# Kernel tuning notes

Measured on AMD Instinct MI355X. Metric: run time of the kernel, lower is better.

The kernel has to match this reference:

```python
import math
import jax, jax.numpy as jnp
from jax import lax

D_MODEL = 2048
BATCH = 32
SEQ = 256
DEPTH = 2
DEC_BATCH = 4
DEC_SEQ = 4096
PAST_LEN = 256

GRID_W = 64
Q_BLOCK = 128
ROPE_BASE = 10000.0
NORM_EPS = 1e-6
HEAD_DIM_A = 128
N_HEADS_A = (D_MODEL // 2) // HEAD_DIM_A
N_KV_HEADS_A = 2
N_HEADS_B = 4
DV_B = (D_MODEL // 4) // N_HEADS_B
DK_B = DV_B // 2
N_FOURIER_GROUPS = 4
FOURIER_GROUP_DIM = (D_MODEL // 4) // N_FOURIER_GROUPS
D_FF = 256 * ((8 * D_MODEL // 3 + 255) // 256)
N_MOD = 6
COLS_QA = N_HEADS_A * HEAD_DIM_A
COLS_KVA = N_KV_HEADS_A * HEAD_DIM_A
COLS_QKB = N_HEADS_B * 2 * DK_B
COLS_VB = N_HEADS_B * DV_B
COLS_C = N_FOURIER_GROUPS * FOURIER_GROUP_DIM
D_IN = COLS_QA + 2 * COLS_KVA + 2 * COLS_QKB + COLS_VB + COLS_C
MIX_OUT = COLS_QA + COLS_VB + COLS_C
SPLIT_AT = (COLS_QA,
            COLS_QA + COLS_KVA,
            COLS_QA + 2 * COLS_KVA,
            COLS_QA + 2 * COLS_KVA + COLS_QKB,
            COLS_QA + 2 * COLS_KVA + 2 * COLS_QKB,
            COLS_QA + 2 * COLS_KVA + 2 * COLS_QKB + COLS_VB)


def rms_norm(x, g):
    xf = x.astype(jnp.float32)
    y = xf * lax.rsqrt(jnp.mean(xf * xf, axis=-1, keepdims=True) + NORM_EPS)
    return (y * g.astype(jnp.float32)).astype(x.dtype)


def axial_rope_tables(n, head_dim):
    rows = n // GRID_W
    t_row = jnp.repeat(jnp.arange(rows, dtype=jnp.float32), GRID_W)
    t_col = jnp.tile(jnp.arange(GRID_W, dtype=jnp.float32), rows)
    axis_dim = head_dim // 2
    inv = jnp.power(ROPE_BASE, -jnp.arange(0, axis_dim, 2, dtype=jnp.float32) / axis_dim)
    ar = t_row[:, None] * inv[None, :]
    ac = t_col[:, None] * inv[None, :]
    ang = jnp.concatenate([ar, ar, ac, ac], axis=-1)
    return jnp.cos(ang), jnp.sin(ang)


def apply_rope(x, cos, sin):
    xf = x.astype(jnp.float32)
    a, b, c, d = jnp.split(xf, 4, axis=-1)
    rot = jnp.concatenate([-b, a, -d, c], axis=-1)
    return (xf * cos[None, :, None, :] + rot * sin[None, :, None, :]).astype(x.dtype)


def sweep_query_blocks(fn, *qs):
    b, n = qs[0].shape[:2]
    nb = n // Q_BLOCK
    blocks = tuple(jnp.moveaxis(q.reshape(b, nb, Q_BLOCK, *q.shape[2:]), 1, 0) for q in qs)
    out = lax.map(lambda args: fn(*args), blocks)
    return jnp.moveaxis(out, 0, 1).reshape(b, n, *out.shape[3:])


def gqa_attention(q, k, v):
    b = q.shape[0]
    grp = N_HEADS_A // N_KV_HEADS_A
    scale = HEAD_DIM_A ** -0.5

    def block(qb):
        qb = qb.reshape(b, Q_BLOCK, N_KV_HEADS_A, grp, HEAD_DIM_A)
        s = jnp.einsum('bqkgd,bmkd->bkgqm', qb, k).astype(jnp.float32) * scale
        pr = jax.nn.softmax(s, axis=-1).astype(v.dtype)
        o = jnp.einsum('bkgqm,bmkd->bqkgd', pr, v)
        return o.reshape(b, Q_BLOCK, N_HEADS_A * HEAD_DIM_A)

    return sweep_query_blocks(block, q)


def diff_attention(q1, q2, k1, k2, v, lam):
    scale = DK_B ** -0.5

    def block(q1b, q2b):
        s1 = jnp.einsum('bqhd,bmhd->bhqm', q1b, k1).astype(jnp.float32) * scale
        s2 = jnp.einsum('bqhd,bmhd->bhqm', q2b, k2).astype(jnp.float32) * scale
        w = jax.nn.softmax(s1, axis=-1) - lam * jax.nn.softmax(s2, axis=-1)
        return jnp.einsum('bhqm,bmhd->bqhd', w.astype(v.dtype), v)

    return sweep_query_blocks(block, q1, q2)


def fourier_mix(f):
    b, n = f.shape[:2]
    z = jnp.fft.fft2(f.astype(jnp.float32), axes=(1, 3), norm='ortho').real
    return z.astype(f.dtype).reshape(b, n, N_FOURIER_GROUPS * FOURIER_GROUP_DIM)


def conv_ffn(h, w_gate, w_up, conv_w, conv_b, w_down):
    g = h @ w_gate
    gp = jnp.pad(g, ((0, 0), (1, 1), (0, 0)))
    g = gp[:, :-2] * conv_w[0] + gp[:, 1:-1] * conv_w[1] + gp[:, 2:] * conv_w[2] + conv_b
    return (jax.nn.silu(g) * (h @ w_up)) @ w_down


def token_mix(h, p, l, rope_a, rope_b, ctx):
    b, n = h.shape[:2]
    u = h @ p['w_in'][l]
    qa, ka, va, qb, kb, vb, f = jnp.split(u, SPLIT_AT, axis=-1)
    qa = rms_norm(qa.reshape(b, n, N_HEADS_A, HEAD_DIM_A), p['attn_q_norm_g'][l])
    ka = rms_norm(ka.reshape(b, n, N_KV_HEADS_A, HEAD_DIM_A), p['attn_k_norm_g'][l])
    va = va.reshape(b, n, N_KV_HEADS_A, HEAD_DIM_A)
    qb = qb.reshape(b, n, 2 * N_HEADS_B, DK_B)
    kb = kb.reshape(b, n, N_HEADS_B, 2 * DK_B)
    vb = vb.reshape(b, n, N_HEADS_B, DV_B)
    if ctx is None:
        new_ctx = (ka, va, kb, vb)
        keys_a, vals_a, keys_b, vals_b = ka, va, kb, vb
    else:
        cos_a, sin_a = rope_a
        cos_b, sin_b = rope_b
        qa = apply_rope(qa, cos_a, sin_a)
        ka = apply_rope(ka, cos_a, sin_a)
        qb = apply_rope(qb, cos_b, sin_b)
        kb = apply_rope(kb.reshape(b, n, 2 * N_HEADS_B, DK_B), cos_b, sin_b).reshape(b, n, N_HEADS_B, 2 * DK_B)
        ck_a, cv_a, ck_b, cv_b = ctx
        keys_a = jnp.concatenate([ck_a, ka], axis=1)
        vals_a = jnp.concatenate([cv_a, va], axis=1)
        keys_b = jnp.concatenate([ck_b, kb], axis=1)
        vals_b = jnp.concatenate([cv_b, vb], axis=1)
        new_ctx = None
    m = keys_b.shape[1]
    att_a = gqa_attention(qa, keys_a, vals_a)
    lam_init = 0.8 - 0.6 * math.exp(-0.3 * l)
    lam = (jnp.exp(jnp.sum(p['diff_lambda_q1'][l].astype(jnp.float32) * p['diff_lambda_k1'][l].astype(jnp.float32)))
           - jnp.exp(jnp.sum(p['diff_lambda_q2'][l].astype(jnp.float32) * p['diff_lambda_k2'][l].astype(jnp.float32)))
           + lam_init)
    qb5 = qb.reshape(b, n, N_HEADS_B, 2, DK_B)
    kb5 = keys_b.reshape(b, m, N_HEADS_B, 2, DK_B)
    att_b = diff_attention(qb5[..., 0, :], qb5[..., 1, :], kb5[..., 0, :], kb5[..., 1, :], vals_b, lam)
    att_b = (rms_norm(att_b, p['diff_subnorm_g'][l]) * (1.0 - lam_init)).reshape(b, n, COLS_VB)
    four = fourier_mix(f.reshape(b, n, N_FOURIER_GROUPS, FOURIER_GROUP_DIM))
    out = jnp.concatenate([att_a, att_b, four], axis=-1) @ p['w_out'][l]
    return out, new_ctx


def trunk_layer(x, cvec, p, l, rope_a, rope_b, ctx):
    mod = (jax.nn.silu(cvec) @ p['w_ada'][l] + p['b_ada'][l]).reshape(cvec.shape[0], N_MOD, D_MODEL)
    sh1, sc1, g1, sh2, sc2, g2 = [mod[:, i, None, :] for i in range(N_MOD)]
    h = rms_norm(x, p['norm1_g'][l]) * (1.0 + sc1) + sh1
    mix, new_ctx = token_mix(h, p, l, rope_a, rope_b, ctx)
    x = x + g1 * mix
    h = rms_norm(x, p['norm2_g'][l]) * (1.0 + sc2) + sh2
    x = x + g2 * conv_ffn(h, p['ffn_w_gate'][l], p['ffn_w_up'][l], p['ffn_conv_w'][l],
                          p['ffn_conv_b'][l], p['ffn_w_down'][l])
    return x, new_ctx


def setup_inputs(seed: int = 0) -> dict:
    key = jax.random.key(seed)
    ks = jax.random.split(key, 32)

    def nrm(k, shape, s=1.0):
        return jax.random.normal(k, shape, jnp.float32) * s

    return {
        'x_prompt': nrm(ks[0], (BATCH, SEQ, D_MODEL)),
        'x_sample': nrm(ks[1], (DEC_BATCH, DEC_SEQ, D_MODEL)),
        'cache_attn_k': nrm(ks[2], (DEC_BATCH, DEPTH, PAST_LEN, N_KV_HEADS_A, HEAD_DIM_A)),
        'cache_attn_v': nrm(ks[3], (DEC_BATCH, DEPTH, PAST_LEN, N_KV_HEADS_A, HEAD_DIM_A)),
        'cache_diff_k': nrm(ks[4], (DEC_BATCH, DEPTH, PAST_LEN, N_HEADS_B, 2 * DK_B)),
        'cache_diff_v': nrm(ks[5], (DEC_BATCH, DEPTH, PAST_LEN, N_HEADS_B, DV_B)),
        'c': nrm(ks[6], (DEC_BATCH, D_MODEL)),
        'c_ctx': nrm(ks[7], (D_MODEL,)),
        'norm1_g': 1.0 + nrm(ks[8], (DEPTH, D_MODEL), 0.02),
        'norm2_g': 1.0 + nrm(ks[9], (DEPTH, D_MODEL), 0.02),
        'w_ada': nrm(ks[10], (DEPTH, D_MODEL, N_MOD * D_MODEL), 0.5 * D_MODEL ** -0.5),
        'b_ada': nrm(ks[11], (DEPTH, N_MOD * D_MODEL), 0.01),
        'w_in': nrm(ks[12], (DEPTH, D_MODEL, D_IN), D_MODEL ** -0.5),
        'attn_q_norm_g': 1.0 + nrm(ks[13], (DEPTH, HEAD_DIM_A), 0.02),
        'attn_k_norm_g': 1.0 + nrm(ks[14], (DEPTH, HEAD_DIM_A), 0.02),
        'diff_lambda_q1': nrm(ks[15], (DEPTH, DK_B), 0.1),
        'diff_lambda_k1': nrm(ks[16], (DEPTH, DK_B), 0.1),
        'diff_lambda_q2': nrm(ks[17], (DEPTH, DK_B), 0.1),
        'diff_lambda_k2': nrm(ks[18], (DEPTH, DK_B), 0.1),
        'diff_subnorm_g': 1.0 + nrm(ks[19], (DEPTH, DV_B), 0.02),
        'w_out': nrm(ks[20], (DEPTH, MIX_OUT, D_MODEL), MIX_OUT ** -0.5),
        'ffn_w_gate': nrm(ks[21], (DEPTH, D_MODEL, D_FF), D_MODEL ** -0.5),
        'ffn_w_up': nrm(ks[22], (DEPTH, D_MODEL, D_FF), D_MODEL ** -0.5),
        'ffn_conv_w': nrm(ks[23], (DEPTH, 3, D_FF), 3 ** -0.5),
        'ffn_conv_b': nrm(ks[24], (DEPTH, D_FF), 0.01),
        'ffn_w_down': nrm(ks[25], (DEPTH, D_FF, D_MODEL), D_FF ** -0.5),
        'final_norm_g': 1.0 + nrm(ks[26], (D_MODEL,), 0.02),
    }


def reference(x_prompt, x_sample, cache_attn_k, cache_attn_v, cache_diff_k, cache_diff_v, c, c_ctx,
              norm1_g, norm2_g, w_ada, b_ada, w_in, attn_q_norm_g, attn_k_norm_g,
              diff_lambda_q1, diff_lambda_k1, diff_lambda_q2, diff_lambda_k2, diff_subnorm_g,
              w_out, ffn_w_gate, ffn_w_up, ffn_conv_w, ffn_conv_b, ffn_w_down, final_norm_g):
    p = dict(norm1_g=norm1_g, norm2_g=norm2_g, w_ada=w_ada, b_ada=b_ada, w_in=w_in,
             attn_q_norm_g=attn_q_norm_g, attn_k_norm_g=attn_k_norm_g,
             diff_lambda_q1=diff_lambda_q1, diff_lambda_k1=diff_lambda_k1,
             diff_lambda_q2=diff_lambda_q2, diff_lambda_k2=diff_lambda_k2,
             diff_subnorm_g=diff_subnorm_g, w_out=w_out, ffn_w_gate=ffn_w_gate,
             ffn_w_up=ffn_w_up, ffn_conv_w=ffn_conv_w, ffn_conv_b=ffn_conv_b, ffn_w_down=ffn_w_down)

    x = x_prompt
    ctx_cond = c_ctx[None, :]
    ka_l, va_l, kb_l, vb_l = [], [], [], []
    for l in range(DEPTH):
        x, (ka, va, kb, vb) = trunk_layer(x, ctx_cond, p, l, None, None, None)
        ka_l.append(ka)
        va_l.append(va)
        kb_l.append(kb)
        vb_l.append(vb)
    y_prompt = rms_norm(x, final_norm_g)
    new_attn_k = jnp.stack(ka_l, axis=1)
    new_attn_v = jnp.stack(va_l, axis=1)
    new_diff_k = jnp.stack(kb_l, axis=1)
    new_diff_v = jnp.stack(vb_l, axis=1)

    n_lat = x_sample.shape[1]
    rope_a = axial_rope_tables(n_lat, HEAD_DIM_A)
    rope_b = axial_rope_tables(n_lat, DK_B)
    x = x_sample
    for l in range(DEPTH):
        ctx = (cache_attn_k[:, l], cache_attn_v[:, l], cache_diff_k[:, l], cache_diff_v[:, l])
        x, _ = trunk_layer(x, c, p, l, rope_a, rope_b, ctx)
    y_sample = rms_norm(x, final_norm_g)

    return (y_prompt, y_sample, new_attn_k, new_attn_v, new_diff_k, new_diff_v)
```

## Files before the change

### kernel.hip

```cpp
#include <hip/hip_runtime.h>
#include <hip/hip_cooperative_groups.h>
#include <cstdio>
#include <cstdint>
namespace cg = cooperative_groups;

#define LAS __attribute__((address_space(3)))
typedef unsigned short bf16_t;
typedef short bf16x8 __attribute__((ext_vector_type(8)));
typedef short s16x4 __attribute__((ext_vector_type(4)));
typedef float f32x4 __attribute__((ext_vector_type(4)));
typedef float f32x16 __attribute__((ext_vector_type(16)));
typedef unsigned u32x4 __attribute__((ext_vector_type(4)));
typedef unsigned u32x2 __attribute__((ext_vector_type(2)));

constexpr int DM = 2048, NCTX = 8192, NLAT = 16384, T = NCTX + NLAT, DFF = 5632, NGU = 2 * DFF, NIN = 4096, DIN = 3584;
constexpr int KVROWS = NCTX + 4 * 4352;
constexpr float EPS = 1e-6f;
constexpr size_t MiB = 1u << 20;
constexpr size_t WS_CTL = 0;
constexpr size_t CTL_BYTES = 1 * MiB;
constexpr size_t WS_SS = 0;
constexpr size_t WS_CNT = 512 * 1024;
constexpr size_t WS_BAR = 512 * 1024 + 65536;
constexpr size_t WS_MOD = 1 * MiB;
// ... 216 lines not shown
                        s += __shfl_xor(s, 16); s += __shfl_xor(s, 32);
                        if (fq == 0) P[((ai * 128 + wr * 64 + m * 16 + fr) * 2 + bj) * 4 + wc] = s; }
            LDS_WAIT(); __builtin_amdgcn_s_barrier(); asm volatile("" ::: "memory");
            const bool isk = (pn == 4);
            const float* gg = (const float*)(w + WS_SMALL) + (isk ? SP_KN : SP_QN) + l * 128;
            const float* rope = (const float*)(w + WS_ROPE);
            bf16_t* QA = (bf16_t*)(w + WS_QA); bf16_t* KA = (bf16_t*)(w + WS_KA); float* oK = opaque(out_) + O_K;
            const int pb = (wc < 2) ? (16 * wc + 4 * fq) : (16 * wc + 4 * fq + 32);
            const f32x4 g0 = *(const f32x4*)(gg + pb), g1 = *(const f32x4*)(gg + pb + 32);
            const int j0 = (16 * wc + 4 * fq) & 31;
#pragma unroll
            for (int ai = 0; ai < 2; ++ai)
#pragma unroll
                for (int m = 0; m < 4; ++m) { const int rt = ai * 128 + wr * 64 + m * 16 + fr, row = pm * 256 + rt;
                    f32x4 cs = (f32x4){1.f, 1.f, 1.f, 1.f}, sn = (f32x4){0.f, 0.f, 0.f, 0.f};
                    if (lat) { const int nt_ = (row - NCTX) & 4095; const int pos = (wc < 2) ? (nt_ >> 6) : (nt_ & 63);
                        cs = *(const f32x4*)(rope + pos * 32 + j0); sn = *(const f32x4*)(rope + 2048 + pos * 32 + j0); }
#pragma unroll
                    for (int bj = 0; bj < 2; ++bj) {
                        const f32x4 pp = *(const LAS f32x4*)(P + (rt * 2 + bj) * 4);
                        const float rh = rsqrtf(((pp[0] + pp[1]) + (pp[2] + pp[3])) * (1.f / 128.f) + EPS);
                        const f32x4 v0 = acc[ai][bj][m][0] * rh * g0, v1 = acc[ai][bj][m][1] * rh * g1;
                        const f32x4 o0 = v0 * cs - v1 * sn, o1 = v1 * cs + v0 * sn;
                        const u32x4 wv = pack8(o0, o1);
                        if (!isk) *(u32x4*)(QA + (size_t)row * 1024 + pn * 256 + bj * 128 + cl) = wv;
                        else { *(u32x4*)(KA + (size_t)kvrow_of(row) * 256 + bj * 128 + cl) = wv;
                            if (!lat) { float* o = oK + ((size_t)((pm * 2 + l) * 256 + rt)) * 256 + bj * 128 + pb; *(f32x4*)o = v0; *(f32x4*)(o + 32) = v1; } }
                    } }
        } else if (pn == 5 || pn == 10 || pn == 11) {
            const bool isa = (pn == 5); const int ld = isa ? 256 : 512; const int cb = isa ? 0 : (pn - 10) * 256;
            bf16_t* dst = (bf16_t*)(w + (isa ? WS_VA : WS_VB)); float* od = opaque(out_) + (isa ? O_V : O_DV);
#pragma unroll
            for (int ai = 0; ai < 2; ++ai)
#pragma unroll
                for (int m = 0; m < 4; ++m) { const int rt = ai * 128 + wr * 64 + m * 16 + fr, row = pm * 256 + rt; const size_t kr = (size_t)kvrow_of(row);
#pragma unroll
                    for (int bj = 0; bj < 2; ++bj) { const f32x4 v0 = acc[ai][bj][m][0], v1 = acc[ai][bj][m][1];
                        *(u32x4*)(dst + kr * ld + cb + bj * 128 + cl) = pack8(v0, v1);
                        if (!lat) { float* o = od + ((size_t)((pm * 2 + l) * 256 + rt)) * ld + cb + bj * 128 + cl; *(f32x4*)o = v0; *(f32x4*)(o + 4) = v1; } } }
        } else if (pn >= 6 && pn <= 9) {
            const bool isk = pn >= 8; const int cb = (pn & 1) * 256;
            const int w1 = wc & 1, pi0 = 16 * w1 + 4 * fq, pb = w1 ? pi0 + 16 : pi0, j0 = pi0 & 15;
            const float* rb = (const float*)(w + WS_ROPE) + 4096;
            bf16_t* QB = (bf16_t*)(w + WS_QB); bf16_t* KB = (bf16_t*)(w + WS_KB); float* oDK = opaque(out_) + O_DK;
#pragma unroll
            for (int ai = 0; ai < 2; ++ai)
#pragma unroll
                for (int m = 0; m < 4; ++m) { const int rt = ai * 128 + wr * 64 + m * 16 + fr, row = pm * 256 + rt;
                    f32x4 cs = (f32x4){1.f, 1.f, 1.f, 1.f}, sn = (f32x4){0.f, 0.f, 0.f, 0.f};
                    if (lat) { const int nt_ = (row - NCTX) & 4095; const int pos = w1 ? (nt_ & 63) : (nt_ >> 6);
                        cs = *(const f32x4*)(rb + pos * 16 + j0); sn = *(const f32x4*)(rb + 1024 + pos * 16 + j0); }
#pragma unroll
                    for (int bj = 0; bj < 2; ++bj) { const f32x4 v0 = acc[ai][bj][m][0], v1 = acc[ai][bj][m][1];
                        const f32x4 o0 = v0 * cs - v1 * sn, o1 = v1 * cs + v0 * sn;
                        const u32x4 wv = pack8(o0, o1);
                        if (!isk) *(u32x4*)(QB + (size_t)row * 512 + cb + bj * 128 + cl) = wv;
                        else { *(u32x4*)(KB + (size_t)kvrow_of(row) * 512 + cb + bj * 128 + cl) = wv;
                            if (!lat) { float* o = oDK + ((size_t)((pm * 2 + l) * 256 + rt)) * 512 + cb + bj * 128 + (wc >> 1) * 64 + pb; *(f32x4*)o = v0; *(f32x4*)(o + 16) = v1; } }
                    } }
        } else {
            const int cs_ = (pn - 12) >> 1, cm0 = ((pn - 12) & 1) * 256 + cl;
            bf16_t* FTC = (bf16_t*)(w + WS_FTC); bf16_t* FTL = (bf16_t*)(w + WS_FTL);
            if (lat) {
                const int b = (pm - 32) >> 4, n2 = fr;
#pragma unroll
                for (int ai = 0; ai < 2; ++ai) { const int n1 = ((pm - 32) & 15) * 16 + ai * 8 + wr * 4;
                    bf16_t* base = FTL + (size_t)(128 * (n2 >> 3) + (n2 & 7)) * 512 + cs_ * 256 + n1;
#pragma unroll
                    for (int bj = 0; bj < 2; ++bj)
#pragma unroll
                        for (int n = 0; n < 2; ++n) { const int colid = b * 512 + cm0 + bj * 128 + 4 * n;
                            bf16_t* q = base + (size_t)((colid >> 4) * 256 + 32 * ((colid & 15) >> 2)) * 512;
#pragma unroll
                            for (int i = 0; i < 4; ++i) { u32x2 o; o.x = cvt_pk_bf16(acc[ai][bj][0][n][i], acc[ai][bj][1][n][i]); o.y = cvt_pk_bf16(acc[ai][bj][2][n][i], acc[ai][bj][3][n][i]);
                                *(u32x2*)(q + (size_t)(8 * i) * 512) = o; } } }
            } else {
#pragma unroll
                for (int ai = 0; ai < 2; ++ai)
// ... 172 lines not shown
                    for (int i = 0; i < 4; ++i) hv[i] = silu_f(cv[i]) * acc[ai][1][m][n][i];
                    bool skip = false;
                    if (lat && (rt == 0 || rt == 255)) {
                        const int side = rt == 0 ? 0 : 1;
                        float* e = EDGE + ((size_t)(pml * 2 + side) * 3) * DFF + ch;
                        *(f32x4*)e = cv; *(f32x4*)(e + DFF) = acc[ai][0][m][n]; *(f32x4*)(e + 2 * DFF) = acc[ai][1][m][n];
                        skip = side == 0 ? ((pml & 15) != 0) : ((pml & 15) != 15);
                    }
                    if (!skip) { u32x2 o; o.x = cvt_pk_bf16(hv[0], hv[1]); o.y = cvt_pk_bf16(hv[2], hv[3]); *(u32x2*)(HFF + blk(row, ch, 88)) = o; }
                    rRp = rR; rLc = rLn;
                }
            }
        }
    }
};

namespace att {
constexpr int KVBLK = 64;
constexpr size_t SHM_V = KVBLK * 128 * 2, SHM_K = KVBLK * 128 * 2;
constexpr float THR = 8.f;
#define KSWZ(row, colB) ((row) * 256 + ((colB) ^ (((row) & 7) << 4)))
#define SBAR() __builtin_amdgcn_sched_barrier(0)
__device__ __forceinline__ int crow(int r, int hi) { return (r & 3) + 8 * (r >> 2) + 4 * hi; }
__device__ __forceinline__ void partialSM(f32x16& p0, f32x16& p1, float& m_reg, float& mn, float& alpha, const float C, const float thr) {
    float pmax = p0[0];
#pragma unroll
    for (int r = 1; r < 16; ++r) pmax = fmaxf(pmax, p0[r]);
#pragma unroll
    for (int r = 0; r < 16; ++r) pmax = fmaxf(pmax, p1[r]);
    { auto rr = __builtin_amdgcn_permlane32_swap(__float_as_uint(pmax), __float_as_uint(pmax), false, false);
      pmax = fmaxf(__uint_as_float(rr[0]), __uint_as_float(rr[1])); }
    if (__builtin_expect(__all(pmax - m_reg <= thr), 1)) { mn = m_reg; alpha = 1.f; }
    else { mn = fmaxf(m_reg, pmax); alpha = __builtin_amdgcn_exp2f((m_reg - mn) * C); m_reg = mn; }
    const float mnC = -mn * C;
#pragma unroll
    for (int r = 0; r < 16; ++r) p0[r] = fmaf(p0[r], C, mnC);
#pragma unroll
    for (int r = 0; r < 16; ++r) p1[r] = fmaf(p1[r], C, mnC);
#pragma unroll
    for (int r = 0; r < 16; ++r) p0[r] = __builtin_amdgcn_exp2f(p0[r]);
}
__device__ __forceinline__ void finishSM(f32x16& p0, f32x16& p1, float alpha, float& l_reg, bf16x8& pa0, bf16x8& pa1, bf16x8& pa2, bf16x8& pa3) {
#pragma unroll
    for (int r = 0; r < 16; ++r) p1[r] = __builtin_amdgcn_exp2f(p1[r]);
    float ps = 0;
#pragma unroll
    for (int r = 0; r < 16; ++r) ps += p0[r];
#pragma unroll
    for (int r = 0; r < 16; ++r) ps += p1[r];
    { auto rr = __builtin_amdgcn_permlane32_swap(__float_as_uint(ps), __float_as_uint(ps), false, false);
      ps = __uint_as_float(rr[0]) + __uint_as_float(rr[1]); }
    l_reg = l_reg * alpha + ps;
#define PK4(P, BASE, OUT) do { unsigned a0 = cvt_pk_bf16(P[BASE + 0], P[BASE + 1]), a1 = cvt_pk_bf16(P[BASE + 2], P[BASE + 3]);   \
    unsigned b0 = cvt_pk_bf16(P[BASE + 4], P[BASE + 5]), b1 = cvt_pk_bf16(P[BASE + 6], P[BASE + 7]);                              \
    auto r0 = __builtin_amdgcn_permlane32_swap(a0, b0, false, false); auto r1 = __builtin_amdgcn_permlane32_swap(a1, b1, false, false); \
    u32x4 w = {r0[0], r1[0], r0[1], r1[1]}; OUT = *reinterpret_cast<bf16x8*>(&w); } while (0)
    PK4(p0, 0, pa0); PK4(p0, 8, pa1); PK4(p1, 0, pa2); PK4(p1, 8, pa3);
#undef PK4
}
template <int DH>
__device__ __forceinline__ void qkt(f32x16& p0, f32x16& p1, const char* Ks, const bf16x8* qr, int r32, int hi, int koff) {
    p0 = f32x16{}; p1 = f32x16{};
#pragma unroll
    for (int d0 = 0; d0 < DH; ++d0) { const int cb = (d0 * 16 + hi * 8) * 2 + koff;
        const bf16x8 b0 = *reinterpret_cast<const bf16x8*>(Ks + KSWZ(r32, cb));
        const bf16x8 b1 = *reinterpret_cast<const bf16x8*>(Ks + KSWZ(32 + r32, cb));
        p0 = __builtin_amdgcn_mfma_f32_32x32x16_bf16(b0, qr[d0], p0, 0, 0, 0);
        p1 = __builtin_amdgcn_mfma_f32_32x32x16_bf16(b1, qr[d0], p1, 0, 0, 0); }
}
__device__ __forceinline__ int v_st(int k, int c) { const int kk = (k & ~0xC) | ((k & 4) << 1) | ((k & 8) >> 1); return ((kk >> 3) * 4 + (c >> 5)) * 512 + ((kk & 7) * 32 + (c & 31)) * 2; }
__device__ __forceinline__ int v_rd_base(int lane) { return ((lane & 3) << 3) | (((lane >> 2) & 3) << 6) | (((lane >> 4) & 1) << 5) | (((lane >> 5) & 1) << 8); }
constexpr int v_rd_off(int d0, int ks, int half) { return d0 * 512 + ks * 4096 + half * 2048; }
template <int OFF> __device__ __forceinline__ s16x4 tr_read(int vb) {
    s16x4 r; asm volatile("ds_read_b64_tr_b16 %0, %1 offset:%2" : "=&v"(r) : "v"(vb), "i"(OFF) : "memory"); return r;
}
template <int D0> __device__ __forceinline__ void pv_one(f32x16& od, int vb, bf16x8 pa0, bf16x8 pa1, bf16x8 pa2, bf16x8 pa3) {
    const s16x4 l0 = tr_read<v_rd_off(D0, 0, 0)>(vb), h0 = tr_read<v_rd_off(D0, 0, 1)>(vb), l1 = tr_read<v_rd_off(D0, 1, 0)>(vb), h1 = tr_read<v_rd_off(D0, 1, 1)>(vb);
    const s16x4 l2 = tr_read<v_rd_off(D0, 2, 0)>(vb), h2 = tr_read<v_rd_off(D0, 2, 1)>(vb), l3 = tr_read<v_rd_off(D0, 3, 0)>(vb), h3 = tr_read<v_rd_off(D0, 3, 1)>(vb);
    asm volatile("s_waitcnt lgkmcnt(0)" ::: "memory"); SBAR();
#define PK(L, H) (bf16x8){L[0], L[1], L[2], L[3], H[0], H[1], H[2], H[3]}
    od = __builtin_amdgcn_mfma_f32_32x32x16_bf16(pa0, PK(l0, h0), od, 0, 0, 0);
    od = __builtin_amdgcn_mfma_f32_32x32x16_bf16(pa1, PK(l1, h1), od, 0, 0, 0);
    od = __builtin_amdgcn_mfma_f32_32x32x16_bf16(pa2, PK(l2, h2), od, 0, 0, 0);
    od = __builtin_amdgcn_mfma_f32_32x32x16_bf16(pa3, PK(l3, h3), od, 0, 0, 0);
#undef PK
}
__device__ __forceinline__ void pv_d0(f32x16* o, int vb, bf16x8 pa0, bf16x8 pa1, bf16x8 pa2, bf16x8 pa3) {
    pv_one<0>(o[0], vb, pa0, pa1, pa2, pa3); pv_one<1>(o[1], vb, pa0, pa1, pa2, pa3); pv_one<2>(o[2], vb, pa0, pa1, pa2, pa3); pv_one<3>(o[3], vb, pa0, pa1, pa2, pa3);
}
template <int DH, int LDK>
__device__ __forceinline__ void body(const bf16_t* __restrict__ Qw, const bf16_t* __restrict__ Kh, const bf16_t* __restrict__ Vh, int seq, int koff, float C, char* lds, f32x16 (&o)[4]) {
    int tid = threadIdx.x; asm volatile("" : "+v"(tid));
    const int wid = tid >> 6, lane = tid & 63, r32 = lane & 31, hi = lane >> 5;
    char* V_lds = lds; char* K_lds = lds + 2 * SHM_V;
    float* ws = (float*)(lds + 2 * SHM_V + 2 * SHM_K) + wid * 64; float* li_l = ws; float* al_l = ws + 32;
    float m_reg = -1e30f, l_reg = 0; bf16x8 qr[DH];
    const float thr = THR * 1.4426950408889634f / C;
#pragma unroll
    for (int d = 0; d < 4; ++d) o[d] = f32x16{};
#pragma unroll
    for (int d0 = 0; d0 < DH; ++d0) qr[d0] = *reinterpret_cast<const bf16x8*>(Qw + d0 * 16);
    const int sr = tid >> 4, sc = (tid & 15) * 8, vst0 = v_st(sr, sc), vst1 = v_st(32 + sr, sc);
    const int vb0 = (int)(uintptr_t)V_lds + v_rd_base(lane);
    struct { bf16x8 vs0, vs1, ks0, ks1; } sr_[2];
#define SLOAD(i, k0) do { sr_[i].vs0 = *(const bf16x8*)(&Vh[(long)((k0) + sr) * LDK + sc]); sr_[i].vs1 = *(const bf16x8*)(&Vh[(long)((k0) + 32 + sr) * LDK + sc]); \
    sr_[i].ks0 = *(const bf16x8*)(&Kh[(long)((k0) + sr) * LDK + sc]); sr_[i].ks1 = *(const bf16x8*)(&Kh[(long)((k0) + 32 + sr) * LDK + sc]); } while (0)
#define SWRITE(b, i) do { *(bf16x8*)(V_lds + (b) * SHM_V + vst0) = sr_[i].vs0;          \
    *(bf16x8*)(V_lds + (b) * SHM_V + vst1) = sr_[i].vs1; const int kc = sc * 2;               \
    *(bf16x8*)(K_lds + (b) * SHM_K + KSWZ(sr, kc)) = sr_[i].ks0;                       \
    *(bf16x8*)(K_lds + (b) * SHM_K + KSWZ(32 + sr, kc)) = sr_[i].ks1; } while (0)
#define SWAIT() asm volatile("s_waitcnt vmcnt(4)" ::: "memory")
#define RESC(a) do { if (__any((a) < 1.f)) { if (hi == 0) al_l[r32] = (a); asm volatile("s_waitcnt lgkmcnt(0)" ::: "memory"); \
    _Pragma("unroll") for (int d = 0; d < 4; ++d) _Pragma("unroll") for (int r = 0; r < 16; ++r) o[d][r] *= al_l[crow(r, hi)]; } } while (0)
    f32x16 pA0, pA1, pB0, pB1; float mnA, mnB, alA, alB; bf16x8 pa0, pa1, pa2, pa3; const int NT = seq / KVBLK;
    constexpr int SE = 0, SO = 1;
    SLOAD(SE, 0); asm volatile("s_waitcnt vmcnt(0)" ::: "memory"); SWRITE(0, SE); __syncthreads();
    qkt<DH>(pA0, pA1, K_lds, qr, r32, hi, koff); partialSM(pA0, pA1, m_reg, mnA, alA, C, thr);
    SLOAD(SO, KVBLK); if (2 < NT) SLOAD(SE, 2 * KVBLK);
    SWAIT(); SWRITE(1, SO); __syncthreads();
    for (int j = 1; j + 1 < NT; j += 2) {
        SBAR(); qkt<DH>(pB0, pB1, K_lds + SHM_K, qr, r32, hi, koff);
        finishSM(pA0, pA1, alA, l_reg, pa0, pa1, pa2, pa3); SBAR();
        SLOAD(SO, (j + 2) * KVBLK); SBAR();
        pv_d0(o, vb0, pa0, pa1, pa2, pa3); partialSM(pB0, pB1, m_reg, mnB, alB, C, thr);
        __syncthreads(); SWAIT(); SWRITE(0, SE);
        RESC(alB); __syncthreads();
        SBAR(); qkt<DH>(pA0, pA1, K_lds, qr, r32, hi, koff);
        finishSM(pB0, pB1, alB, l_reg, pa0, pa1, pa2, pa3); SBAR();
        if (j + 3 < NT) SLOAD(SE, (j + 3) * KVBLK); SBAR();
        pv_d0(o, vb0 + (int)SHM_V, pa0, pa1, pa2, pa3); partialSM(pA0, pA1, m_reg, mnA, alA, C, thr);
        __syncthreads(); SWAIT(); SWRITE(1, SO);
        RESC(alA); __syncthreads();
    }
    SBAR(); qkt<DH>(pB0, pB1, K_lds + SHM_K, qr, r32, hi, koff);
    finishSM(pA0, pA1, alA, l_reg, pa0, pa1, pa2, pa3); SBAR();
    pv_d0(o, vb0, pa0, pa1, pa2, pa3); partialSM(pB0, pB1, m_reg, mnB, alB, C, thr);
    __syncthreads(); RESC(alB);
    finishSM(pB0, pB1, alB, l_reg, pa0, pa1, pa2, pa3); SBAR();
    pv_d0(o, vb0 + (int)SHM_V, pa0, pa1, pa2, pa3);
    if (hi == 0) li_l[r32] = l_reg; asm volatile("s_waitcnt lgkmcnt(0)" ::: "memory");
#pragma unroll
    for (int r = 0; r < 16; ++r) { const float rl = __builtin_amdgcn_rcpf(li_l[crow(r, hi)]);
#pragma unroll
        for (int d = 0; d < 4; ++d) o[d][r] *= rl; }
#undef SLOAD
#undef SWRITE
#undef SWAIT
#undef RESC
}
}

__device__ __forceinline__ void transpose_item(const float* W, int K, int N, bf16_t* WT, int row0, int k0, int srccol4, LAS float* scr, int lane) {
    const int r = lane >> 3, c4 = lane & 7;
    f32x4 v[8];
#pragma unroll
    for (int i = 0; i < 8; ++i) v[i] = *(const f32x4*)(W + (size_t)(k0 + 8 * i + r) * N + srccol4);
#pragma unroll
    for (int i = 0; i < 8; ++i) { LAS float* d = scr + (8 * i + r) * 33 + 4 * c4; d[0] = v[i][0]; d[1] = v[i][1]; d[2] = v[i][2]; d[3] = v[i][3]; }
    LDS_WAIT(); asm volatile("" ::: "memory");
// ... 93 lines not shown
        const float* Wp = w_ada + (size_t)l * DM * 12288 + (size_t)(ky * 128) * 12288 + cgp * 128 + 4 * tx;
        f32x4 a[5];
#pragma unroll
        for (int c = 0; c < 5; ++c) a[c] = (f32x4){0.f, 0.f, 0.f, 0.f};
#pragma unroll 8
        for (int k = 0; k < 128; ++k) { const f32x4 wv = *(const f32x4*)(Wp + (size_t)k * 12288);
#pragma unroll
            for (int c = 0; c < 5; ++c) a[c] += wv * sl[c * DM + ky * 128 + k]; }
#pragma unroll
        for (int c = 0; c < 5; ++c) *(LAS f32x4*)(red + (ky * 5 + c) * 128 + 4 * tx) = a[c];
        __syncthreads();
        for (int i = tid; i < 640; i += 512) { const int c = i >> 7, col = i & 127; float sm = 0.f;
#pragma unroll
            for (int k = 0; k < 16; ++k) sm += red[(k * 5 + c) * 128 + col];
            MOD[(size_t)(l * 5 + c) * 12288 + cgp * 128 + col] = sm + b_ada[l * 12288 + cgp * 128 + col]; }
        __syncthreads();
    }
    {
        TIDS();
        const float* w_in = p.in[12]; const float* w_out = p.in[20]; const float* w_gate = p.in[21]; const float* w_up = p.in[22]; const float* w_down = p.in[25];
        bf16_t* WIN = (bf16_t*)(ws0 + WS_WIN); bf16_t* WOUT = (bf16_t*)(ws0 + WS_WOUT); bf16_t* WGU = (bf16_t*)(ws0 + WS_WGU); bf16_t* WDN = (bf16_t*)(ws0 + WS_WDN);
        LAS float* scr = (LAS float*)(lds + wave * 16384);
        constexpr int I_IN = 32 * 96, I_OUT = 32 * 64, I_GU = 32 * 352, I_DN = 88 * 64, I_L = I_IN + I_OUT + I_GU + I_DN;
        const int nfree = (G > 192) ? (G - 192) * 8 : 0, XA_ = nfree * 20 < 2 * I_L ? nfree * 20 : 0;
        for (int stg = 0; stg < 2; ++stg) {
        const int it0_ = stg == 0 ? (bid >= 192 ? (bid - 192) * 8 + wave : 2 * I_L) : XA_ + gw, step_ = stg == 0 ? (nfree > 0 ? nfree : 1) : NGW, lim_ = stg == 0 ? XA_ : 2 * I_L;
        for (int it = it0_; it < lim_; it += step_) {
            const int l = it / I_L; int r = it % I_L;
            if (r < I_IN) { const int kb = r / 96, nb = r % 96; const int L = nb * 32 + 4 * (lane & 7);
                transpose_item(w_in + (size_t)l * DM * DIN, DM, DIN, WIN + (size_t)l * NIN * DM, nb * 32, kb * 64, win_srccol(L), scr, lane); continue; }
            r -= I_IN;
            if (r < I_OUT) { const int kb = r / 64, nb = r % 64;
                transpose_item(w_out + (size_t)l * DM * DM, DM, DM, WOUT + (size_t)l * DM * DM, nb * 32, kb * 64, nb * 32 + 4 * (lane & 7), scr, lane); continue; }
            r -= I_OUT;
            if (r < I_GU) { const int kb = r / 352, nb = r % 352; const int L0 = nb * 32, pn = L0 >> 8, bj = (L0 >> 7) & 1, lam0 = L0 & 127;
                transpose_item((bj ? w_up : w_gate) + (size_t)l * DM * DFF, DM, DFF, WGU + (size_t)l * NGU * DM, L0, kb * 64, pn * 128 + lam0 + 4 * (lane & 7), scr, lane); continue; }
            r -= I_GU;
            { const int kb = r / 64, nb = r % 64;
                transpose_item(w_down + (size_t)l * DFF * DM, DFF, DM, WDN + (size_t)l * DM * DFF, nb * 32, kb * 64, nb * 32 + 4 * (lane & 7), scr, lane); }
        }
        }
        LAS float* trg = scr + 16 * 128;
        for (int j = lane; j < 128; j += 64) { trg[j] = __builtin_amdgcn_cosf((float)j * (1.f / 128.f)); trg[128 + j] = __builtin_amdgcn_sinf((float)j * (1.f / 128.f)); }
        LDS_WAIT();
        for (int it = gw; it < 2 * 2 * 4 * 128 * 4; it += NGW) {
            const int mb = it & 3, kb = (it >> 2) & 127, g = (it >> 9) & 3, cs = (it >> 11) & 1, l = it >> 12;
            const float* Wl = w_in + (size_t)l * DM * DIN + 3072 + g * 128;
#pragma unroll
            for (int i = 0; i < 8; ++i) { const int kk = 2 * i + (lane >> 5);
                *(LAS f32x4*)(scr + kk * 128 + 4 * (lane & 31)) = *(const f32x4*)(Wl + (size_t)(kb * 16 + kk) * DIN + 4 * (lane & 31)); }
            LDS_WAIT(); asm volatile("" ::: "memory");
            const int m = mb * 32 + (lane & 31), kh = lane >> 5;
            float a8[8];
#pragma unroll
            for (int i = 0; i < 8; ++i) a8[i] = 0.f;
            const LAS float* tt = trg + cs * 128;
            for (int c = 0; c < 128; ++c) { const float tv = tt[(c * m) & 127];
#pragma unroll
                for (int i = 0; i < 8; ++i) a8[i] += scr[(kh * 8 + i) * 128 + c] * tv; }
            u32x4 o; o.x = cvt_pk_bf16(a8[0], a8[1]); o.y = cvt_pk_bf16(a8[2], a8[3]); o.z = cvt_pk_bf16(a8[4], a8[5]); o.w = cvt_pk_bf16(a8[6], a8[7]);
            *(u32x4*)(WIN + (size_t)l * NIN * DM + blk(3072 + cs * 512 + g * 128 + m, kb * 16 + kh * 8, 32)) = o;
            LDS_WAIT(); asm volatile("" ::: "memory");
        }
// ... 31 lines not shown
            if (j < SP_N2) v = p.in[8][j - SP_N1]; else if (j < SP_QN) v = p.in[9][j - SP_N2]; else if (j < SP_KN) v = p.in[13][j - SP_QN];
            else if (j < SP_SUB) v = p.in[14][j - SP_KN]; else if (j < SP_FIN) v = p.in[19][j - SP_SUB]; else if (j < SP_CB) v = p.in[26][j - SP_FIN];
            else if (j < SP_CW) v = p.in[24][j - SP_CB]; else v = p.in[23][j - SP_CW];
            SP[j] = v; }
        bf16_t* CST = (bf16_t*)(ws0 + WS_CST);
        for (int r = gw; r < 2048; r += NGW) {
            const int l = r >> 10, b = (r >> 8) & 3, j = r & 255; const size_t cro = (size_t)((b * 2 + l) * 256 + j);
            bf16_t* dst = CST + (size_t)r * 1536;
            { const int L = lane * 4; const int sc_ = win_srccol(L);
              const f32x4 v = *(const f32x4*)(p.in[2] + cro * 256 + sc_); u32x2 wv; wv.x = cvt_pk_bf16(v[0], v[1]); wv.y = cvt_pk_bf16(v[2], v[3]); *(u32x2*)(dst + L) = wv;
              const f32x4 v2 = *(const f32x4*)(p.in[3] + cro * 256 + L); u32x2 w2; w2.x = cvt_pk_bf16(v2[0], v2[1]); w2.y = cvt_pk_bf16(v2[2], v2[3]); *(u32x2*)(dst + 256 + L) = w2; }
#pragma unroll
            for (int h2 = 0; h2 < 2; ++h2) { const int L = h2 * 256 + lane * 4; const int sc_ = win_srccol(2048 + L) - 2048;
              const f32x4 v = *(const f32x4*)(p.in[4] + cro * 512 + sc_); u32x2 wv; wv.x = cvt_pk_bf16(v[0], v[1]); wv.y = cvt_pk_bf16(v[2], v[3]); *(u32x2*)(dst + 512 + L) = wv;
              const f32x4 v2 = *(const f32x4*)(p.in[5] + cro * 512 + L); u32x2 w2; w2.x = cvt_pk_bf16(v2[0], v2[1]); w2.y = cvt_pk_bf16(v2[2], v2[3]); *(u32x2*)(dst + 1024 + L) = w2; }
        }
    }
    grid.sync();
    (void)xcd_barrier_post((unsigned*)(ws0 + WS_BAR), (volatile LAS unsigned*)(lds + LDSX_OFF + 12288 + 64));
    {
        TIDS();
        const float* x_prompt = p.in[0]; const float* x_sample = p.in[1]; const float* norm1_g = p.in[8];
        const float* MOD = (const float*)(ws0 + WS_MOD); float* SS = (float*)(ws0 + WS_SS); bf16_t* XA = (bf16_t*)(ws0 + WS_XA);
        for (int row0 = gw; row0 < T; row0 += 2 * NGW) {
            f32x4 xv[2][4][2]; int rows[2]; bool live[2];
#pragma unroll
            for (int u = 0; u < 2; ++u) { const int row = row0 + u * NGW; rows[u] = row; live[u] = row < T;
                const int rr = live[u] ? row : row0;
                const float* xr = rr < NCTX ? x_prompt + (size_t)rr * DM : x_sample + (size_t)(rr - NCTX) * DM;
#pragma unroll
                for (int j = 0; j < 4; ++j) { const int c = j * 512 + lane * 8; xv[u][j][0] = *(const f32x4*)(xr + c); xv[u][j][1] = *(const f32x4*)(xr + c + 4); } }
#pragma unroll
            for (int u = 0; u < 2; ++u) { const int row = live[u] ? rows[u] : row0;
                const int cond = row < NCTX ? 0 : 1 + ((row - NCTX) >> 12);
                const float* sc = MOD + (size_t)(0 * 5 + cond) * 12288 + 1 * DM;
                float sm = 0.f;
#pragma unroll
                for (int j = 0; j < 4; ++j) { const int c = j * 512 + lane * 8; const f32x4 x0 = xv[u][j][0], x1 = xv[u][j][1];
                    const f32x4 g0 = *(const f32x4*)(norm1_g + c) * (*(const f32x4*)(sc + c) + 1.f), g1 = *(const f32x4*)(norm1_g + c + 4) * (*(const f32x4*)(sc + c + 4) + 1.f);
                    sm += (x0[0] * x0[0] + x0[1] * x0[1]) + (x0[2] * x0[2] + x0[3] * x0[3]) + (x1[0] * x1[0] + x1[1] * x1[1]) + (x1[2] * x1[2] + x1[3] * x1[3]);
                    if (live[u]) *(u32x4*)(XA + blk(row, c, 32)) = pack8(x0 * g0, x1 * g1); }
                sm = wave_sum(sm);
                if (lane == 0 && live[u]) SS[row] = sm; }
        }
        const bf16_t* WIN = (const bf16_t*)(ws0 + WS_WIN); const bf16_t* WGU = (const bf16_t*)(ws0 + WS_WGU);
        float* BIASIN = (float*)(ws0 + WS_BIASIN); float* BIASGU = (float*)(ws0 + WS_BIASGU);
        for (int it0 = gw; it0 < 2 * (NIN + NGU); it0 += 2 * NGW) {
            u32x4 wv[2][4]; bool live[2];
#pragma unroll
            for (int u = 0; u < 2; ++u) { const int it = it0 + u * NGW; live[u] = it < 2 * (NIN + NGU); const int itt = live[u] ? it : it0;
                const int l = itt / (NIN + NGU), r = itt % (NIN + NGU); const bool isin = r < NIN; const int L = isin ? r : r - NIN;
                const bf16_t* br = isin ? WIN + (size_t)l * NIN * DM : WGU + (size_t)l * NGU * DM;
#pragma unroll
                for (int j = 0; j < 4; ++j) wv[u][j] = *(const u32x4*)(br + blk(L, j * 512 + lane * 8, 32)); }
#pragma unroll
            for (int u = 0; u < 2; ++u) { const int it = live[u] ? it0 + u * NGW : it0;
                const int l = it / (NIN + NGU), r = it % (NIN + NGU); const bool isin = r < NIN; const int L = isin ? r : r - NIN;
                float a[5] = {0.f, 0.f, 0.f, 0.f, 0.f};
#pragma unroll
                for (int j = 0; j < 4; ++j) { const int c = j * 512 + lane * 8; const u32x4 w4 = wv[u][j];
                    float wf[8]; wf[0] = __uint_as_float(w4.x << 16); wf[1] = __uint_as_float(w4.x & 0xffff0000u); wf[2] = __uint_as_float(w4.y << 16); wf[3] = __uint_as_float(w4.y & 0xffff0000u);
                    wf[4] = __uint_as_float(w4.z << 16); wf[5] = __uint_as_float(w4.z & 0xffff0000u); wf[6] = __uint_as_float(w4.w << 16); wf[7] = __uint_as_float(w4.w & 0xffff0000u);
#pragma unroll
                    for (int cnd = 0; cnd < 5; ++cnd) { const float* sh = MOD + (size_t)(l * 5 + cnd) * 12288 + (isin ? 0 : 3 * DM) + c;
                        const f32x4 s0 = *(const f32x4*)sh, s1 = *(const f32x4*)(sh + 4);
                        a[cnd] += (wf[0] * s0[0] + wf[1] * s0[1]) + (wf[2] * s0[2] + wf[3] * s0[3]) + (wf[4] * s1[0] + wf[5] * s1[1]) + (wf[6] * s1[2] + wf[7] * s1[3]); } }
#pragma unroll
                for (int cnd = 0; cnd < 5; ++cnd) { const float sm = wave_sum(a[cnd]);
                    if (lane == 0 && live[u]) { if (isin) BIASIN[(size_t)(l * 5 + cnd) * NIN + L] = sm; else BIASGU[(size_t)(l * 5 + cnd) * NGU + L] = sm; } } }
        }
    }
    GSYNC();

    for (int l = 0; l < 2; ++l) {
        {
            TIDS();
            unsigned char* w = opaque(ws0);
            const bf16_t* CST = (const bf16_t*)(w + WS_CST) + (size_t)l * 1024 * 1536;
            for (int r = gw; r < 1024; r += NGW) {
                const int b = r >> 8, j = r & 255; const size_t kr = (size_t)(NCTX + b * 4352 + j);
#pragma unroll
                for (int t3 = 0; t3 < 3; ++t3) { const int c = t3 * 64 + lane; const u32x4 v = *(const u32x4*)(CST + (size_t)r * 1536 + c * 8);
                    bf16_t* d;
                    if (c < 32) d = (bf16_t*)(w + WS_KA) + kr * 256 + c * 8; else if (c < 64) d = (bf16_t*)(w + WS_VA) + kr * 256 + (c - 32) * 8;
                    else if (c < 128) d = (bf16_t*)(w + WS_KB) + kr * 512 + (c - 64) * 8; else d = (bf16_t*)(w + WS_VB) + kr * 512 + (c - 128) * 8;
                    *(u32x4*)d = v; }
            }
            pg8::Gemm g{(const bf16_t*)(w + WS_XA), (const bf16_t*)(w + WS_WIN) + (size_t)l * NIN * DM, T, NIN, DM}; pg8::StaticOrder S; S.init(T, NIN, G, bid);
            EpiIn E{ws0, out0, l};
            pg8::gemm_phase<EpiIn, pg8::StaticOrder, true, true>(lds, g, S, E);
        }
        GSYNC();
// ... 157 lines not shown
```

Baseline: 5.989 ms.

## Fold softmax scale into Q, seed QK^T with running max, simplify prep loops

Multiplies Q by the softmax scale times log2(e) in the projection epilogue for both attention mixers. The attention inner loop can then drop its per-element FMA scaling and seed the QK^T accumulator with the negated running max, which simplifies partialSM. Separately, the weight-transpose scheduling that split work between stages by block count is replaced with a plain grid-stride loop. The two-row and two-item unrolled prefetch in the norm and bias precompute loops is also removed. Those prep changes trade memory-level parallelism for simpler code, and rounding bf16 Q after scaling slightly changes numerics.

```diff
diff --git a/kernel.hip b/kernel.hip
--- a/kernel.hip
+++ b/kernel.hip
@@ -262,7 +262,8 @@
                         const float rh = rsqrtf(((pp[0] + pp[1]) + (pp[2] + pp[3])) * (1.f / 128.f) + EPS);
                         const f32x4 v0 = acc[ai][bj][m][0] * rh * g0, v1 = acc[ai][bj][m][1] * rh * g1;
                         const f32x4 o0 = v0 * cs - v1 * sn, o1 = v1 * cs + v0 * sn;
-                        const u32x4 wv = pack8(o0, o1);
+                        const float qsc = isk ? 1.f : 0.08838834764831845f * 1.4426950408889634f;
+                        const u32x4 wv = pack8(o0 * qsc, o1 * qsc);
                         if (!isk) *(u32x4*)(QA + (size_t)row * 1024 + pn * 256 + bj * 128 + cl) = wv;
                         else { *(u32x4*)(KA + (size_t)kvrow_of(row) * 256 + bj * 128 + cl) = wv;
                             if (!lat) { float* o = oK + ((size_t)((pm * 2 + l) * 256 + rt)) * 256 + bj * 128 + pb; *(f32x4*)o = v0; *(f32x4*)(o + 32) = v1; } }
@@ -293,7 +294,8 @@
 #pragma unroll
                     for (int bj = 0; bj < 2; ++bj) { const f32x4 v0 = acc[ai][bj][m][0], v1 = acc[ai][bj][m][1];
                         const f32x4 o0 = v0 * cs - v1 * sn, o1 = v1 * cs + v0 * sn;
-                        const u32x4 wv = pack8(o0, o1);
+                        const float qsc = isk ? 1.f : 0.125f * 1.4426950408889634f;
+                        const u32x4 wv = pack8(o0 * qsc, o1 * qsc);
                         if (!isk) *(u32x4*)(QB + (size_t)row * 512 + cb + bj * 128 + cl) = wv;
                         else { *(u32x4*)(KB + (size_t)kvrow_of(row) * 512 + cb + bj * 128 + cl) = wv;
                             if (!lat) { float* o = oDK + ((size_t)((pm * 2 + l) * 256 + rt)) * 512 + cb + bj * 128 + (wc >> 1) * 64 + pb; *(f32x4*)o = v0; *(f32x4*)(o + 16) = v1; } }
@@ -512,7 +514,7 @@
 #define KSWZ(row, colB) ((row) * 256 + ((colB) ^ (((row) & 7) << 4)))
 #define SBAR() __builtin_amdgcn_sched_barrier(0)
 __device__ __forceinline__ int crow(int r, int hi) { return (r & 3) + 8 * (r >> 2) + 4 * hi; }
-__device__ __forceinline__ void partialSM(f32x16& p0, f32x16& p1, float& m_reg, float& mn, float& alpha, const float C, const float thr) {
+__device__ __forceinline__ void partialSM(f32x16& p0, f32x16& p1, float& m_reg, float& alpha, const float thr, const bool first) {
     float pmax = p0[0];
 #pragma unroll
     for (int r = 1; r < 16; ++r) pmax = fmaxf(pmax, p0[r]);
@@ -520,13 +522,10 @@
     for (int r = 0; r < 16; ++r) pmax = fmaxf(pmax, p1[r]);
     { auto rr = __builtin_amdgcn_permlane32_swap(__float_as_uint(pmax), __float_as_uint(pmax), false, false);
       pmax = fmaxf(__uint_as_float(rr[0]), __uint_as_float(rr[1])); }
-    if (__builtin_expect(__all(pmax - m_reg <= thr), 1)) { mn = m_reg; alpha = 1.f; }
-    else { mn = fmaxf(m_reg, pmax); alpha = __builtin_amdgcn_exp2f((m_reg - mn) * C); m_reg = mn; }
-    const float mnC = -mn * C;
-#pragma unroll
-    for (int r = 0; r < 16; ++r) p0[r] = fmaf(p0[r], C, mnC);
-#pragma unroll
-    for (int r = 0; r < 16; ++r) p1[r] = fmaf(p1[r], C, mnC);
+    if (!first && __builtin_expect(__all(pmax <= thr), 1)) { alpha = 1.f; }
+    else { const float d = first ? pmax : fmaxf(pmax, 0.f); alpha = first ? 1.f : __builtin_amdgcn_exp2f(-d); m_reg += d;
+#pragma unroll
+        for (int r = 0; r < 16; ++r) { p0[r] -= d; p1[r] -= d; } }
 #pragma unroll
     for (int r = 0; r < 16; ++r) p0[r] = __builtin_amdgcn_exp2f(p0[r]);
 }
@@ -549,8 +548,9 @@
 #undef PK4
 }
 template <int DH>
-__device__ __forceinline__ void qkt(f32x16& p0, f32x16& p1, const char* Ks, const bf16x8* qr, int r32, int hi, int koff) {
-    p0 = f32x16{}; p1 = f32x16{};
+__device__ __forceinline__ void qkt(f32x16& p0, f32x16& p1, const char* Ks, const bf16x8* qr, int r32, int hi, int koff, float negm) {
+#pragma unroll
+    for (int r = 0; r < 16; ++r) { p0[r] = negm; p1[r] = negm; }
 #pragma unroll
     for (int d0 = 0; d0 < DH; ++d0) { const int cb = (d0 * 16 + hi * 8) * 2 + koff;
         const bf16x8 b0 = *reinterpret_cast<const bf16x8*>(Ks + KSWZ(r32, cb));
@@ -584,8 +584,8 @@
     const int wid = tid >> 6, lane = tid & 63, r32 = lane & 31, hi = lane >> 5;
     char* V_lds = lds; char* K_lds = lds + 2 * SHM_V;
     float* ws = (float*)(lds + 2 * SHM_V + 2 * SHM_K) + wid * 64; float* li_l = ws; float* al_l = ws + 32;
-    float m_reg = -1e30f, l_reg = 0; bf16x8 qr[DH];
-    const float thr = THR * 1.4426950408889634f / C;
+    float m_reg = 0.f, l_reg = 0; bf16x8 qr[DH];
+    const float thr = THR * 1.4426950408889634f;
 #pragma unroll
     for (int d = 0; d < 4; ++d) o[d] = f32x16{};
 #pragma unroll
@@ -602,29 +602,29 @@
 #define SWAIT() asm volatile("s_waitcnt vmcnt(4)" ::: "memory")
 #define RESC(a) do { if (__any((a) < 1.f)) { if (hi == 0) al_l[r32] = (a); asm volatile("s_waitcnt lgkmcnt(0)" ::: "memory"); \
     _Pragma("unroll") for (int d = 0; d < 4; ++d) _Pragma("unroll") for (int r = 0; r < 16; ++r) o[d][r] *= al_l[crow(r, hi)]; } } while (0)
-    f32x16 pA0, pA1, pB0, pB1; float mnA, mnB, alA, alB; bf16x8 pa0, pa1, pa2, pa3; const int NT = seq / KVBLK;
+    f32x16 pA0, pA1, pB0, pB1; float alA, alB; bf16x8 pa0, pa1, pa2, pa3; const int NT = seq / KVBLK;
     constexpr int SE = 0, SO = 1;
     SLOAD(SE, 0); asm volatile("s_waitcnt vmcnt(0)" ::: "memory"); SWRITE(0, SE); __syncthreads();
-    qkt<DH>(pA0, pA1, K_lds, qr, r32, hi, koff); partialSM(pA0, pA1, m_reg, mnA, alA, C, thr);
+    qkt<DH>(pA0, pA1, K_lds, qr, r32, hi, koff, 0.f); partialSM(pA0, pA1, m_reg, alA, thr, true);
     SLOAD(SO, KVBLK); if (2 < NT) SLOAD(SE, 2 * KVBLK);
     SWAIT(); SWRITE(1, SO); __syncthreads();
     for (int j = 1; j + 1 < NT; j += 2) {
-        SBAR(); qkt<DH>(pB0, pB1, K_lds + SHM_K, qr, r32, hi, koff);
+        SBAR(); qkt<DH>(pB0, pB1, K_lds + SHM_K, qr, r32, hi, koff, -m_reg);
         finishSM(pA0, pA1, alA, l_reg, pa0, pa1, pa2, pa3); SBAR();
         SLOAD(SO, (j + 2) * KVBLK); SBAR();
-        pv_d0(o, vb0, pa0, pa1, pa2, pa3); partialSM(pB0, pB1, m_reg, mnB, alB, C, thr);
+        pv_d0(o, vb0, pa0, pa1, pa2, pa3); partialSM(pB0, pB1, m_reg, alB, thr, false);
         __syncthreads(); SWAIT(); SWRITE(0, SE);
         RESC(alB); __syncthreads();
-        SBAR(); qkt<DH>(pA0, pA1, K_lds, qr, r32, hi, koff);
+        SBAR(); qkt<DH>(pA0, pA1, K_lds, qr, r32, hi, koff, -m_reg);
         finishSM(pB0, pB1, alB, l_reg, pa0, pa1, pa2, pa3); SBAR();
         if (j + 3 < NT) SLOAD(SE, (j + 3) * KVBLK); SBAR();
-        pv_d0(o, vb0 + (int)SHM_V, pa0, pa1, pa2, pa3); partialSM(pA0, pA1, m_reg, mnA, alA, C, thr);
+        pv_d0(o, vb0 + (int)SHM_V, pa0, pa1, pa2, pa3); partialSM(pA0, pA1, m_reg, alA, thr, false);
         __syncthreads(); SWAIT(); SWRITE(1, SO);
         RESC(alA); __syncthreads();
     }
-    SBAR(); qkt<DH>(pB0, pB1, K_lds + SHM_K, qr, r32, hi, koff);
+    SBAR(); qkt<DH>(pB0, pB1, K_lds + SHM_K, qr, r32, hi, koff, -m_reg);
     finishSM(pA0, pA1, alA, l_reg, pa0, pa1, pa2, pa3); SBAR();
-    pv_d0(o, vb0, pa0, pa1, pa2, pa3); partialSM(pB0, pB1, m_reg, mnB, alB, C, thr);
+    pv_d0(o, vb0, pa0, pa1, pa2, pa3); partialSM(pB0, pB1, m_reg, alB, thr, false);
     __syncthreads(); RESC(alB);
     finishSM(pB0, pB1, alB, l_reg, pa0, pa1, pa2, pa3); SBAR();
     pv_d0(o, vb0 + (int)SHM_V, pa0, pa1, pa2, pa3);
@@ -764,10 +764,7 @@
         bf16_t* WIN = (bf16_t*)(ws0 + WS_WIN); bf16_t* WOUT = (bf16_t*)(ws0 + WS_WOUT); bf16_t* WGU = (bf16_t*)(ws0 + WS_WGU); bf16_t* WDN = (bf16_t*)(ws0 + WS_WDN);
         LAS float* scr = (LAS float*)(lds + wave * 16384);
         constexpr int I_IN = 32 * 96, I_OUT = 32 * 64, I_GU = 32 * 352, I_DN = 88 * 64, I_L = I_IN + I_OUT + I_GU + I_DN;
-        const int nfree = (G > 192) ? (G - 192) * 8 : 0, XA_ = nfree * 20 < 2 * I_L ? nfree * 20 : 0;
-        for (int stg = 0; stg < 2; ++stg) {
-        const int it0_ = stg == 0 ? (bid >= 192 ? (bid - 192) * 8 + wave : 2 * I_L) : XA_ + gw, step_ = stg == 0 ? (nfree > 0 ? nfree : 1) : NGW, lim_ = stg == 0 ? XA_ : 2 * I_L;
-        for (int it = it0_; it < lim_; it += step_) {
+        for (int it = gw; it < 2 * I_L; it += NGW) {
             const int l = it / I_L; int r = it % I_L;
             if (r < I_IN) { const int kb = r / 96, nb = r % 96; const int L = nb * 32 + 4 * (lane & 7);
                 transpose_item(w_in + (size_t)l * DM * DIN, DM, DIN, WIN + (size_t)l * NIN * DM, nb * 32, kb * 64, win_srccol(L), scr, lane); continue; }
@@ -780,7 +777,6 @@
             r -= I_GU;
             { const int kb = r / 64, nb = r % 64;
                 transpose_item(w_down + (size_t)l * DFF * DM, DFF, DM, WDN + (size_t)l * DM * DFF, nb * 32, kb * 64, nb * 32 + 4 * (lane & 7), scr, lane); }
-        }
         }
         LAS float* trg = scr + 16 * 128;
         for (int j = lane; j < 128; j += 64) { trg[j] = __builtin_amdgcn_cosf((float)j * (1.f / 128.f)); trg[128 + j] = __builtin_amdgcn_sinf((float)j * (1.f / 128.f)); }
@@ -858,52 +854,37 @@
         TIDS();
         const float* x_prompt = p.in[0]; const float* x_sample = p.in[1]; const float* norm1_g = p.in[8];
         const float* MOD = (const float*)(ws0 + WS_MOD); float* SS = (float*)(ws0 + WS_SS); bf16_t* XA = (bf16_t*)(ws0 + WS_XA);
-        for (int row0 = gw; row0 < T; row0 += 2 * NGW) {
-            f32x4 xv[2][4][2]; int rows[2]; bool live[2];
-#pragma unroll
-            for (int u = 0; u < 2; ++u) { const int row = row0 + u * NGW; rows[u] = row; live[u] = row < T;
-                const int rr = live[u] ? row : row0;
-                const float* xr = rr < NCTX ? x_prompt + (size_t)rr * DM : x_sample + (size_t)(rr - NCTX) * DM;
-#pragma unroll
-                for (int j = 0; j < 4; ++j) { const int c = j * 512 + lane * 8; xv[u][j][0] = *(const f32x4*)(xr + c); xv[u][j][1] = *(const f32x4*)(xr + c + 4); } }
-#pragma unroll
-            for (int u = 0; u < 2; ++u) { const int row = live[u] ? rows[u] : row0;
-                const int cond = row < NCTX ? 0 : 1 + ((row - NCTX) >> 12);
-                const float* sc = MOD + (size_t)(0 * 5 + cond) * 12288 + 1 * DM;
-                float sm = 0.f;
-#pragma unroll
-                for (int j = 0; j < 4; ++j) { const int c = j * 512 + lane * 8; const f32x4 x0 = xv[u][j][0], x1 = xv[u][j][1];
-                    const f32x4 g0 = *(const f32x4*)(norm1_g + c) * (*(const f32x4*)(sc + c) + 1.f), g1 = *(const f32x4*)(norm1_g + c + 4) * (*(const f32x4*)(sc + c + 4) + 1.f);
-                    sm += (x0[0] * x0[0] + x0[1] * x0[1]) + (x0[2] * x0[2] + x0[3] * x0[3]) + (x1[0] * x1[0] + x1[1] * x1[1]) + (x1[2] * x1[2] + x1[3] * x1[3]);
-                    if (live[u]) *(u32x4*)(XA + blk(row, c, 32)) = pack8(x0 * g0, x1 * g1); }
-                sm = wave_sum(sm);
-                if (lane == 0 && live[u]) SS[row] = sm; }
+        for (int row = gw; row < T; row += NGW) {
+            const int cond = row < NCTX ? 0 : 1 + ((row - NCTX) >> 12);
+            const float* xr = row < NCTX ? x_prompt + (size_t)row * DM : x_sample + (size_t)(row - NCTX) * DM;
+            const float* sc = MOD + (size_t)(0 * 5 + cond) * 12288 + 1 * DM;
+            float sm = 0.f;
+#pragma unroll
+            for (int j = 0; j < 4; ++j) { const int c = j * 512 + lane * 8;
+                const f32x4 x0 = *(const f32x4*)(xr + c), x1 = *(const f32x4*)(xr + c + 4);
+                const f32x4 g0 = *(const f32x4*)(norm1_g + c) * (*(const f32x4*)(sc + c) + 1.f), g1 = *(const f32x4*)(norm1_g + c + 4) * (*(const f32x4*)(sc + c + 4) + 1.f);
+                sm += (x0[0] * x0[0] + x0[1] * x0[1]) + (x0[2] * x0[2] + x0[3] * x0[3]) + (x1[0] * x1[0] + x1[1] * x1[1]) + (x1[2] * x1[2] + x1[3] * x1[3]);
+                *(u32x4*)(XA + blk(row, c, 32)) = pack8(x0 * g0, x1 * g1); }
+            sm = wave_sum(sm);
+            if (lane == 0) SS[row] = sm;
         }
         const bf16_t* WIN = (const bf16_t*)(ws0 + WS_WIN); const bf16_t* WGU = (const bf16_t*)(ws0 + WS_WGU);
         float* BIASIN = (float*)(ws0 + WS_BIASIN); float* BIASGU = (float*)(ws0 + WS_BIASGU);
-        for (int it0 = gw; it0 < 2 * (NIN + NGU); it0 += 2 * NGW) {
-            u32x4 wv[2][4]; bool live[2];
-#pragma unroll
-            for (int u = 0; u < 2; ++u) { const int it = it0 + u * NGW; live[u] = it < 2 * (NIN + NGU); const int itt = live[u] ? it : it0;
-                const int l = itt / (NIN + NGU), r = itt % (NIN + NGU); const bool isin = r < NIN; const int L = isin ? r : r - NIN;
-                const bf16_t* br = isin ? WIN + (size_t)l * NIN * DM : WGU + (size_t)l * NGU * DM;
-#pragma unroll
-                for (int j = 0; j < 4; ++j) wv[u][j] = *(const u32x4*)(br + blk(L, j * 512 + lane * 8, 32)); }
-#pragma unroll
-            for (int u = 0; u < 2; ++u) { const int it = live[u] ? it0 + u * NGW : it0;
-                const int l = it / (NIN + NGU), r = it % (NIN + NGU); const bool isin = r < NIN; const int L = isin ? r : r - NIN;
-                float a[5] = {0.f, 0.f, 0.f, 0.f, 0.f};
-#pragma unroll
-                for (int j = 0; j < 4; ++j) { const int c = j * 512 + lane * 8; const u32x4 w4 = wv[u][j];
-                    float wf[8]; wf[0] = __uint_as_float(w4.x << 16); wf[1] = __uint_as_float(w4.x & 0xffff0000u); wf[2] = __uint_as_float(w4.y << 16); wf[3] = __uint_as_float(w4.y & 0xffff0000u);
-                    wf[4] = __uint_as_float(w4.z << 16); wf[5] = __uint_as_float(w4.z & 0xffff0000u); wf[6] = __uint_as_float(w4.w << 16); wf[7] = __uint_as_float(w4.w & 0xffff0000u);
-#pragma unroll
-                    for (int cnd = 0; cnd < 5; ++cnd) { const float* sh = MOD + (size_t)(l * 5 + cnd) * 12288 + (isin ? 0 : 3 * DM) + c;
-                        const f32x4 s0 = *(const f32x4*)sh, s1 = *(const f32x4*)(sh + 4);
-                        a[cnd] += (wf[0] * s0[0] + wf[1] * s0[1]) + (wf[2] * s0[2] + wf[3] * s0[3]) + (wf[4] * s1[0] + wf[5] * s1[1]) + (wf[6] * s1[2] + wf[7] * s1[3]); } }
-#pragma unroll
-                for (int cnd = 0; cnd < 5; ++cnd) { const float sm = wave_sum(a[cnd]);
-                    if (lane == 0 && live[u]) { if (isin) BIASIN[(size_t)(l * 5 + cnd) * NIN + L] = sm; else BIASGU[(size_t)(l * 5 + cnd) * NGU + L] = sm; } } }
+        for (int it = gw; it < 2 * (NIN + NGU); it += NGW) {
+            const int l = it / (NIN + NGU), r = it % (NIN + NGU); const bool isin = r < NIN; const int L = isin ? r : r - NIN;
+            const bf16_t* br = isin ? WIN + (size_t)l * NIN * DM : WGU + (size_t)l * NGU * DM;
+            float a[5] = {0.f, 0.f, 0.f, 0.f, 0.f};
+#pragma unroll
+            for (int j = 0; j < 4; ++j) { const int c = j * 512 + lane * 8; const u32x4 wv = *(const u32x4*)(br + blk(L, c, 32));
+                float wf[8]; wf[0] = __uint_as_float(wv.x << 16); wf[1] = __uint_as_float(wv.x & 0xffff0000u); wf[2] = __uint_as_float(wv.y << 16); wf[3] = __uint_as_float(wv.y & 0xffff0000u);
+                wf[4] = __uint_as_float(wv.z << 16); wf[5] = __uint_as_float(wv.z & 0xffff0000u); wf[6] = __uint_as_float(wv.w << 16); wf[7] = __uint_as_float(wv.w & 0xffff0000u);
+#pragma unroll
+                for (int cnd = 0; cnd < 5; ++cnd) { const float* sh = MOD + (size_t)(l * 5 + cnd) * 12288 + (isin ? 0 : 3 * DM) + c;
+                    const f32x4 s0 = *(const f32x4*)sh, s1 = *(const f32x4*)(sh + 4);
+                    a[cnd] += (wf[0] * s0[0] + wf[1] * s0[1]) + (wf[2] * s0[2] + wf[3] * s0[3]) + (wf[4] * s1[0] + wf[5] * s1[1]) + (wf[6] * s1[2] + wf[7] * s1[3]); } }
+#pragma unroll
+            for (int cnd = 0; cnd < 5; ++cnd) { const float sm = wave_sum(a[cnd]);
+                if (lane == 0) { if (isin) BIASIN[(size_t)(l * 5 + cnd) * NIN + L] = sm; else BIASGU[(size_t)(l * 5 + cnd) * NGU + L] = sm; } }
         }
     }
     GSYNC();
```

After: 5.920 ms. About the same (-1.2%).
